# Kernel optimization log

Hardware: AMD Instinct MI355X
Metric: run time of the kernel (lower is better)

## Reference

```python
"""Hybrid parallel-head-group backbone layer for a latent diffusion / flow-matching generator.

Inputs:
  x      (BATCH, SEQ, D_MODEL)     noisy latent tokens, flattened grid (row = t // GRID_W, col = t % GRID_W)
  c      (BATCH, D_MODEL)          per-sample conditioning vector (timestep + pooled condition)
  ctx    (BATCH, CTX_LEN, D_MODEL) context token sequence (un-noised prefix of the same trunk)
  c_ctx  (D_MODEL,)                learned constant modulation vector for context tokens
  per-layer weights stacked over DEPTH.
Output:
  (BATCH, SEQ, D_MODEL) updated latent stream.

Each layer: adaLN-modulated pre-RMSNorm -> one combined input projection whose columns are split
into two head groups: (A) 2-D neighbourhood attention (8x16 clamped window, learned 2-D relative
position bias, axial rotary on latent-latent scores, QK-norm, plus all context keys in the same
softmax) and (B) gated short convolution B * conv3(C * u). Each branch is multiplied by its own
SiLU gate path, outputs are concatenated and mapped by one output projection, then added to the
residual with the adaLN gate.
"""
import jax, jax.numpy as jnp
from jax import lax

D_MODEL = 1024
BATCH = 8
SEQ = 2048
DEPTH = 1

GRID_W = 64
CTX_LEN = 256
D_MIX = D_MODEL
D_ATTN = D_MIX // 2
D_CONV = D_MIX - D_ATTN
HEAD_DIM = 64
N_HEADS = D_ATTN // HEAD_DIM
WIN_H = 8
WIN_W = 16
CONV_K = 3
ROPE_THETA = 10000.0
RMS_EPS = 1e-6
SPLIT_POINTS = (D_ATTN, 2 * D_ATTN, 3 * D_ATTN, 4 * D_ATTN,
                4 * D_ATTN + D_CONV, 4 * D_ATTN + 2 * D_CONV, 4 * D_ATTN + 3 * D_CONV)
D_IN = 4 * D_ATTN + 4 * D_CONV


def rmsnorm(x, g):
    xf = x.astype(jnp.float32)
    y = xf * lax.rsqrt(jnp.mean(xf * xf, axis=-1, keepdims=True) + RMS_EPS)
    return (y * g.astype(jnp.float32)).astype(x.dtype)


def adaln(cond, w_ada, b_ada):
    m = jax.nn.silu(cond) @ w_ada + b_ada
    return jnp.split(m, 3, axis=-1)


def heads(t):
    return t.reshape(*t.shape[:-1], N_HEADS, HEAD_DIM)


def axial_rope(t, n_cols):
    S = t.shape[1]
    nf = HEAD_DIM // 4
    inv = ROPE_THETA ** (-jnp.arange(nf, dtype=jnp.float32) / nf)
    pos = jnp.arange(S, dtype=jnp.int32)
    row = (pos // n_cols).astype(jnp.float32)
    col = (pos % n_cols).astype(jnp.float32)
    ang = jnp.stack([row[:, None] * inv, col[:, None] * inv], axis=1)
    cos = jnp.cos(ang)[:, None, :, None, :]
    sin = jnp.sin(ang)[:, None, :, None, :]
    tf = t.astype(jnp.float32).reshape(*t.shape[:-1], 2, 2, nf)
    rot = jnp.stack([-tf[..., 1, :], tf[..., 0, :]], axis=-2)
    return (tf * cos + rot * sin).reshape(t.shape).astype(t.dtype)


def neighbourhood_attention(q, k, v, kc, vc, rpb):
    Bn, S, H, Dh = q.shape
    rows = S // GRID_W
    wh = min(WIN_H, rows)
    scale = Dh ** -0.5
    q_plain = q.reshape(Bn, rows, GRID_W, H, Dh)
    q_rot = axial_rope(q, GRID_W).reshape(Bn, rows, GRID_W, H, Dh)
    k_rot = axial_rope(k, GRID_W).reshape(Bn, rows, GRID_W, H, Dh)
    v_g = v.reshape(Bn, rows, GRID_W, H, Dh)
    qi = jnp.arange(rows)
    row_start = jnp.clip(qi - wh // 2, 0, rows - wh)
    row_idx = row_start[:, None] + jnp.arange(wh)[None, :]
    k_rows = k_rot[:, row_idx]
    v_rows = v_g[:, row_idx]
    cols = jnp.arange(GRID_W)
    col_start = jnp.clip(cols - WIN_W // 2, 0, GRID_W - WIN_W)
    col_valid = (cols[None, :] >= col_start[:, None]) & (cols[None, :] < col_start[:, None] + WIN_W)
    dr = row_idx - qi[:, None] + (WIN_H - 1)
    dc = jnp.clip(cols[None, :] - cols[:, None] + (WIN_W - 1), 0, 2 * WIN_W - 2)
    bias = rpb[:, dr[:, None, :, None], dc[None, :, None, :]].astype(jnp.float32)
    s_lat = jnp.einsum('biqhd,birkhd->bhiqrk', q_rot, k_rows,
                       preferred_element_type=jnp.float32) * scale + bias
    s_lat = jnp.where(col_valid[:, None, :], s_lat, -jnp.inf)
    s_ctx = jnp.einsum('biqhd,blhd->bhiql', q_plain, kc,
                       preferred_element_type=jnp.float32) * scale
    n_lat = wh * GRID_W
    s = jnp.concatenate([s_lat.reshape(*s_lat.shape[:4], n_lat), s_ctx], axis=-1)
    p = jax.nn.softmax(s, axis=-1).astype(v.dtype)
    p_lat = p[..., :n_lat].reshape(s_lat.shape)
    p_ctx = p[..., n_lat:]
    o = (jnp.einsum('bhiqrk,birkhd->biqhd', p_lat, v_rows)
         + jnp.einsum('bhiql,blhd->biqhd', p_ctx, vc))
    return o.reshape(Bn, S, H * Dh)


def context_attention(qc, kc, vc):
    Bn, L, H, Dh = qc.shape
    s = jnp.einsum('blhd,bmhd->bhlm', qc, kc, preferred_element_type=jnp.float32) * (Dh ** -0.5)
    p = jax.nn.softmax(s, axis=-1).astype(vc.dtype)
    return jnp.einsum('bhlm,bmhd->blhd', p, vc).reshape(Bn, L, H * Dh)


def centred_short_conv(u, w, b):
    L = u.shape[1]
    pad = CONV_K // 2
    up = jnp.pad(u, ((0, 0), (pad, pad), (0, 0)))
    y = b
    for i in range(CONV_K):
        y = y + up[:, i:i + L] * w[i]
    return y


def gated_short_conv(u, bg, cg, zc, conv_w, conv_b):
    return bg * centred_short_conv(cg * u, conv_w, conv_b) * jax.nn.silu(zc)


def hybrid_layer(x, ctx, c, c_ctx, w_ada, b_ada, norm_g, w_in, q_norm_g, k_norm_g,
                 rpb, conv_w, conv_b, w_out, update_ctx):
    shift, scale, gate = adaln(c, w_ada, b_ada)
    shift_c, scale_c, gate_c = adaln(c_ctx, w_ada, b_ada)
    h = rmsnorm(x, norm_g) * (1 + scale[:, None]) + shift[:, None]
    hc = rmsnorm(ctx, norm_g) * (1 + scale_c) + shift_c
    q, k, v, za, u, bg, cg, zc = jnp.split(h @ w_in, SPLIT_POINTS, axis=-1)
    q = rmsnorm(heads(q), q_norm_g)
    k = rmsnorm(heads(k), k_norm_g)
    if update_ctx:
        qc, kc, vc, zac, uc, bgc, cgc, zcc = jnp.split(hc @ w_in, SPLIT_POINTS, axis=-1)
    else:
        kc, vc = jnp.split(hc @ w_in[:, D_ATTN:3 * D_ATTN], 2, axis=-1)
    kc = rmsnorm(heads(kc), k_norm_g)
    vc = heads(vc)
    attn = neighbourhood_attention(q, k, heads(v), kc, vc, rpb) * jax.nn.silu(za)
    conv = gated_short_conv(u, bg, cg, zc, conv_w, conv_b)
    x_new = x + gate[:, None] * (jnp.concatenate([attn, conv], axis=-1) @ w_out)
    if update_ctx:
        qc = rmsnorm(heads(qc), q_norm_g)
        attn_c = context_attention(qc, kc, vc) * jax.nn.silu(zac)
        conv_c = gated_short_conv(uc, bgc, cgc, zcc, conv_w, conv_b)
        ctx_new = ctx + gate_c * (jnp.concatenate([attn_c, conv_c], axis=-1) @ w_out)
    else:
        ctx_new = ctx
    return x_new, ctx_new


def setup_inputs(seed: int = 0) -> dict:
    key = jax.random.key(seed)
    ks = jax.random.split(key, 14)
    f32 = jnp.float32
    x = jax.random.normal(ks[0], (BATCH, SEQ, D_MODEL), f32)
    c = jax.random.normal(ks[1], (BATCH, D_MODEL), f32)
    ctx = jax.random.normal(ks[2], (BATCH, CTX_LEN, D_MODEL), f32)
    c_ctx = jax.random.normal(ks[3], (D_MODEL,), f32)
    w_ada = jax.random.normal(ks[4], (DEPTH, D_MODEL, 3 * D_MODEL), f32) * (0.5 * D_MODEL ** -0.5)
    b_ada = jax.random.normal(ks[5], (DEPTH, 3 * D_MODEL), f32) * 0.01
    norm_g = 1.0 + 0.1 * jax.random.normal(ks[6], (DEPTH, D_MODEL), f32)
    w_in = jax.random.normal(ks[7], (DEPTH, D_MODEL, D_IN), f32) * D_MODEL ** -0.5
    q_norm_g = 1.0 + 0.1 * jax.random.normal(ks[8], (DEPTH, HEAD_DIM), f32)
    k_norm_g = 1.0 + 0.1 * jax.random.normal(ks[9], (DEPTH, HEAD_DIM), f32)
    rpb = 0.1 * jax.random.normal(ks[10], (DEPTH, N_HEADS, 2 * WIN_H - 1, 2 * WIN_W - 1), f32)
    conv_w = jax.random.normal(ks[11], (DEPTH, CONV_K, D_CONV), f32) * CONV_K ** -0.5
    conv_b = 0.01 * jax.random.normal(ks[12], (DEPTH, D_CONV), f32)
    w_out = jax.random.normal(ks[13], (DEPTH, D_MIX, D_MODEL), f32) * D_MIX ** -0.5
    return {"x": x, "c": c, "ctx": ctx, "c_ctx": c_ctx, "w_ada": w_ada, "b_ada": b_ada,
            "norm_g": norm_g, "w_in": w_in, "q_norm_g": q_norm_g, "k_norm_g": k_norm_g,
            "rpb": rpb, "conv_w": conv_w, "conv_b": conv_b, "w_out": w_out}


def reference(x, c, ctx, c_ctx, w_ada, b_ada, norm_g, w_in, q_norm_g, k_norm_g,
              rpb, conv_w, conv_b, w_out):
    for l in range(DEPTH):
        x, ctx = hybrid_layer(x, ctx, c, c_ctx, w_ada[l], b_ada[l], norm_g[l], w_in[l],
                              q_norm_g[l], k_norm_g[l], rpb[l], conv_w[l], conv_b[l], w_out[l],
                              update_ctx=(l < DEPTH - 1))
    return x
```

## Files before the change

kernel.hip:

```cpp
#include <hip/hip_runtime.h>
#include <hip/hip_cooperative_groups.h>
#include <cstdio>
#include <cstdint>
namespace cg = cooperative_groups;

#ifndef N_LAUNCH_MODE
#define N_LAUNCH_MODE 1
#endif

#ifndef PROBE_REP
#define PROBE_REP -1
#endif

#define LAS __attribute__((address_space(3)))
typedef unsigned short bf16_t;
typedef short bf16x8 __attribute__((ext_vector_type(8)));
typedef float f32x4 __attribute__((ext_vector_type(4)));
typedef float f32x2 __attribute__((ext_vector_type(2)));
typedef unsigned u32x4 __attribute__((ext_vector_type(4)));
typedef unsigned u32x2 __attribute__((ext_vector_type(2)));
typedef __bf16 bf16x2_t __attribute__((ext_vector_type(2)));

constexpr int NBATCH = 8, SEQ = 2048, DM = 1024, CTXL = 256, NH = 8, HD = 64;
constexpr int MLAT = NBATCH * SEQ, MCTX = NBATCH * CTXL, MTOT = MLAT + MCTX;
// ... 287 lines not shown
#undef PG8_SB
#undef PG8_STAGE
#undef PG8_LDA
#undef PG8_LDB
#undef PG8_MMA
#undef PG8_WAIT_V
#undef PG8_WAIT_L
#undef PG8_BAR
#undef PG8_SCHED
}

__device__ __forceinline__ int wt_dst_row(int c) {
    if (c < 1024) {
        const int base = c & ~511, local = c & 511, head = local >> 6, d = local & 63;
        const int pnl = head >> 2, wc = head & 3, bj = d >> 5, n = (d >> 4) & 1, f = d & 15, fq = f >> 2, j = f & 3;
        return base + pnl * 256 + 128 * bj + 32 * wc + 8 * fq + 4 * n + j;
    } else if (c < 2048) {
        return c;
    } else {
        const int type = (c - 2048) >> 9, ch = (c - 2048) & 511, ct = ch >> 6, chl = ch & 63;
        const int wc = chl >> 4, fq = (chl >> 2) & 3, j = chl & 3, bj = type >> 1, n = type & 1;
        return 2048 + ct * 256 + 128 * bj + 32 * wc + 8 * fq + 4 * n + j;
    }
}
template <bool PERMUTE>
__device__ __forceinline__ void p0_transpose_item(const float* W, int N, bf16_t* WT, LAS float* scr, int item, int lane) {
    const int nblk = N / 32, kb = item / nblk, nb = item % nblk, k0 = 64 * kb, n0 = 32 * nb;
    const int loff = (lane >> 5) * N + (lane & 31);
#pragma unroll
    for (int hh = 0; hh < 2; ++hh) {
        float tv[16];
#pragma unroll
        for (int i = 0; i < 16; ++i) { const float* wu = W + (size_t)(k0 + 2 * (16 * hh + i)) * N + n0; tv[i] = wu[loff]; }
#pragma unroll
        for (int i = 0; i < 16; ++i) scr[(2 * (16 * hh + i) + (lane >> 5)) * 33 + (lane & 31)] = tv[i];
    }
    asm volatile("s_waitcnt lgkmcnt(0)" ::: "memory");
    const int c = lane & 7;
#pragma unroll
    for (int j = 0; j < 4; ++j) { const int n = (lane >> 3) + 8 * j; const LAS float* s = scr + (8 * c) * 33 + n;
        u32x4 o; o.x = cvtpk(s[0 * 33], s[1 * 33]); o.y = cvtpk(s[2 * 33], s[3 * 33]); o.z = cvtpk(s[4 * 33], s[5 * 33]); o.w = cvtpk(s[6 * 33], s[7 * 33]);
        const int drow = PERMUTE ? wt_dst_row(n0 + n) : (n0 + n);
        *(u32x4*)(WT + (size_t)drow * KDIM + k0 + 8 * c) = o; }
    asm volatile("s_waitcnt lgkmcnt(0)" ::: "memory");
}

__device__ __forceinline__ void phase0(const Params& p, LAS unsigned char* lds) {
    const int tid = threadIdx.x, lane = tid & 63, wave = __builtin_amdgcn_readfirstlane(tid >> 6);
    const int G = gridDim.x;
    LAS float* scr = (LAS float*)(lds + wave * 8704);
    bf16_t* WT = (bf16_t*)(p.ws + WS_WT); bf16_t* WO = (bf16_t*)(p.ws + WS_WO);
    float* ADAP = (float*)(p.ws + WS_ADAP);
    const int gw = wave * G + blockIdx.x, NGW = G * 8;
    constexpr int N_ADA = 1536, N_TIN = (KDIM / 64) * (DIN / 32), N_TOUT = (KDIM / 64) * (DM / 32);
    for (int it = gw; it < N_ADA + N_TIN + N_TOUT; it += NGW) {
        if (it < N_ADA) {
            const int cgp = it % 96, kc = it / 96, col = cgp * 32 + (lane & 31), kh = (lane >> 5) * 32, k0 = kc * 64;
#pragma unroll
            for (int r = 0; r < 9; ++r) { const float v = (r < 8) ? p.c[r * 1024 + k0 + lane] : p.c_ctx[k0 + lane]; scr[r * 64 + lane] = v * (1.0f / (1.0f + __expf(-v))); }
            asm volatile("s_waitcnt lgkmcnt(0)" ::: "memory");
            float a[9];
#pragma unroll
            for (int r = 0; r < 9; ++r) a[r] = 0.f;
            const float* wp = p.w_ada + (size_t)(k0 + kh) * NADA + col;
#pragma unroll 16
            for (int kk = 0; kk < 32; ++kk) {
                const float w = wp[(size_t)kk * NADA];
#pragma unroll
                for (int r = 0; r < 9; ++r) a[r] += scr[r * 64 + kh + kk] * w;
            }
#pragma unroll
            for (int r = 0; r < 9; ++r) { a[r] += __shfl_xor(a[r], 32); if (lane < 32) ADAP[(size_t)(kc * 9 + r) * NADA + col] = a[r]; }
            asm volatile("s_waitcnt lgkmcnt(0)" ::: "memory");
        } else if (it < N_ADA + N_TIN) {
            p0_transpose_item<true>(p.w_in, DIN, WT, scr, it - N_ADA, lane);
        } else {
            p0_transpose_item<false>(p.w_out, DM, WO, scr, it - N_ADA - N_TIN, lane);
        }
    }
    if (blockIdx.x == 0) {
        float* rope = (float*)(p.ws + WS_ROPE);
        if (tid < 16) {
            double inv = 1.0; for (int i = 0; i < tid; ++i) inv *= 0.5623413251903491;
            const double a = (double)(float)inv;
            double s = 0.0, c = 0.0, term = 1.0;
            for (int n = 0; n < 24; ++n) { if ((n & 1) == 0) c += ((n & 2) ? -term : term); else s += ((n & 2) ? -term : term); term *= a / (double)(n + 1); }
            double cp = 1.0, sp = 0.0;
            for (int pos = 0; pos < 64; ++pos) { rope[pos * 16 + tid] = (float)cp; rope[1024 + pos * 16 + tid] = (float)sp; const double cn = cp * c - sp * s, sn = sp * c + cp * s; cp = cn; sp = sn; }
        }
        if (wave == 1) {
            float mq = fabsf(p.q_norm_g[lane]), mk = fabsf(p.k_norm_g[lane]), mr = 0.f;
            for (int i = lane; i < NH * 15 * 31; i += 64) mr = fmaxf(mr, fabsf(p.rpb[i]));
#pragma unroll
            for (int o = 1; o < 64; o <<= 1) { mq = fmaxf(mq, __shfl_xor(mq, o)); mk = fmaxf(mk, __shfl_xor(mk, o)); mr = fmaxf(mr, __shfl_xor(mr, o)); }
            if (lane == 0) *(float*)(p.ws + WS_BND) = (8.0f * mq * mk + mr) * LOG2E;
        }
    }
}

template <int NR>
__device__ __forceinline__ void p1_rows(const float* src0, bf16_t* dst0, const LAS float* mult, const LAS float* shf, int lane) {
    f32x4 v[NR][4];
#pragma unroll
    for (int r = 0; r < NR; ++r)
#pragma unroll
        for (int j = 0; j < 4; ++j) v[r][j] = __builtin_nontemporal_load((const f32x4*)(src0 + (size_t)r * DM) + lane + 64 * j);
#pragma unroll
    for (int r = 0; r < NR; ++r) {
        float s = 0.f;
#pragma unroll
        for (int j = 0; j < 4; ++j) { const f32x4 t = v[r][j] * v[r][j]; s += (t[0] + t[1]) + (t[2] + t[3]); }
        const float rinv = __builtin_amdgcn_rsqf(wave_sum(s) * (1.0f / DM) + RMS_EPS);
        u32x2* o8 = (u32x2*)(dst0 + (size_t)r * DM) + lane;
#pragma unroll
        for (int j = 0; j < 4; ++j) {
            const f32x4 mu = *(const LAS f32x4*)(mult + 4 * lane + 256 * j), sv = *(const LAS f32x4*)(shf + 4 * lane + 256 * j);
            const f32x4 h = v[r][j] * rinv * mu + sv;
            u32x2 w; w.x = cvtpk(h[0], h[1]); w.y = cvtpk(h[2], h[3]); o8[64 * j] = w;
        }
    }
}
__device__ __forceinline__ void phase1(const Params& p, LAS unsigned char* lds) {
    const int tid = threadIdx.x, lane = tid & 63, wave = __builtin_amdgcn_readfirstlane(tid >> 6);
    LAS float* multL = (LAS float*)lds; LAS float* shfL = (LAS float*)(lds + 4096); LAS float* multC = (LAS float*)(lds + 8192); LAS float* shfC = (LAS float*)(lds + 12288);
    const float* ADAP = (const float*)(p.ws + WS_ADAP);
    bf16_t* XN = (bf16_t*)(p.ws + WS_XN); float* GATE = (float*)(p.ws + WS_GATE);
    for (int slot = blockIdx.x; slot < 256; slot += gridDim.x) {
        const int ci = slot >> 5;
        __syncthreads();
        for (int k = tid; k < 1024; k += NTHREADS) {
            float sh = p.b_ada[k], scl = p.b_ada[1024 + k], shc = sh, sclc = scl;
#pragma unroll
            for (int kc = 0; kc < 16; ++kc) {
                sh += ADAP[(size_t)(kc * 9 + ci) * NADA + k]; scl += ADAP[(size_t)(kc * 9 + ci) * NADA + 1024 + k];
                shc += ADAP[(size_t)(kc * 9 + 8) * NADA + k]; sclc += ADAP[(size_t)(kc * 9 + 8) * NADA + 1024 + k];
            }
            const float g = p.norm_g[k];
            multL[k] = g * (1.0f + scl); shfL[k] = sh; multC[k] = g * (1.0f + sclc); shfC[k] = shc;
            if ((slot & 31) == 0) {
                float gt = p.b_ada[2048 + k];
#pragma unroll
                for (int kc = 0; kc < 16; ++kc) gt += ADAP[(size_t)(kc * 9 + ci) * NADA + 2048 + k];
                GATE[ci * DM + k] = gt;
            }
        }
        __syncthreads();
        const size_t r0 = (size_t)slot * 64 + wave * 8;
        p1_rows<4>(p.x + r0 * DM, XN + r0 * DM, multL, shfL, lane);
        p1_rows<4>(p.x + (r0 + 4) * DM, XN + (r0 + 4) * DM, multL, shfL, lane);
        { const size_t rc = (size_t)slot * 8 + wave; p1_rows<1>(p.ctx + rc * DM, XN + ((size_t)MLAT + rc) * DM, multC, shfC, lane); }
    }
}

constexpr int A_CH = 13, A_NS = 6, A_D = 5, A_RING = 32768, A_SLOT = 16384;
__device__ __forceinline__ int swz_k(int key) { return ((key >> 1) & 1) * 2 + ((key >> 3) & 1) * 4; }
__device__ __forceinline__ int swz_v(int d) { return ((d >> 1) & 1) * 2 + ((d >> 2) & 1) * 4; }

__device__ __forceinline__ void glds16(const void* gsrc, unsigned lds_dst) { unsigned keep;
    asm volatile("s_mov_b32 %0, m0\n\ts_mov_b32 m0, %2\n\ts_nop 0\n\tglobal_load_lds_dwordx4 %1, off\n\ts_mov_b32 m0, %0" : "=&s"(keep) : "v"(gsrc), "s"(lds_dst) : "memory"); }

__device__ __forceinline__ void gload16_async(bf16x8& dst, const void* ptr) { asm volatile("global_load_dwordx4 %0, %1, off" : "+v"(dst) : "v"(ptr) : "memory"); }
__device__ __forceinline__ void gload8_async(u32x2& dst, const void* ptr) { asm volatile("global_load_dwordx2 %0, %1, off" : "+v"(dst) : "v"(ptr) : "memory"); }

template <bool LAT>
__device__ __forceinline__ void att_blk(const LAS unsigned char* kc, unsigned ko0, unsigned ko1, const LAS unsigned char* vc, unsigned vo,
                                        const bf16x8 q0, const bf16x8 q1, const LAS float* tb, float B2, unsigned vmask, f32x4 (&o)[4], float& lsum) {
    const bf16x8 k00 = *(const LAS bf16x8*)(kc + ko0), k01 = *(const LAS bf16x8*)(kc + ko1), k10 = *(const LAS bf16x8*)(kc + ko0 + 512), k11 = *(const LAS bf16x8*)(kc + ko1 + 512);
    bf16x8 vf[4];
#pragma unroll
    for (int db = 0; db < 4; ++db) vf[db] = *(const LAS bf16x8*)(vc + vo + db * 2048);
    const f32x4 zero4 = {0.f, 0.f, 0.f, 0.f};
    f32x4 s0 = __builtin_amdgcn_mfma_f32_16x16x32_bf16(k00, q0, zero4, 0, 0, 0); s0 = __builtin_amdgcn_mfma_f32_16x16x32_bf16(k01, q1, s0, 0, 0, 0);
    f32x4 s1 = __builtin_amdgcn_mfma_f32_16x16x32_bf16(k10, q0, zero4, 0, 0, 0); s1 = __builtin_amdgcn_mfma_f32_16x16x32_bf16(k11, q1, s1, 0, 0, 0);
    float pj[8];
#pragma unroll
    for (int j = 0; j < 8; ++j) {
        const float sv = (j < 4 ? s0[j] : s1[j - 4]);
        if (LAT) { const float e = __builtin_amdgcn_exp2f(sv + tb[j]); pj[j] = ((vmask >> j) & 1u) ? e : 0.f; }
        else pj[j] = __builtin_amdgcn_exp2f(sv - B2);
        lsum += pj[j];
    }
    u32x4 pw; pw.x = cvtpk(pj[0], pj[1]); pw.y = cvtpk(pj[2], pj[3]); pw.z = cvtpk(pj[4], pj[5]); pw.w = cvtpk(pj[6], pj[7]);
    const bf16x8 pb = __builtin_bit_cast(bf16x8, pw);
#pragma unroll
    for (int db = 0; db < 4; ++db) o[db] = __builtin_amdgcn_mfma_f32_16x16x32_bf16(vf[db], pb, o[db], 0, 0, 0);
}

__device__ __forceinline__ void phase3(const Params& p, LAS unsigned char* lds) {
    const int tid = threadIdx.x, lane = tid & 63, wave = __builtin_amdgcn_readfirstlane(tid >> 6);
    LAS float* btab = (LAS float*)lds;
    const float B2 = *(const float*)(p.ws + WS_BND);
    for (int idx = tid; idx < NH * 15 * 64; idx += NTHREADS) {
        const int c = idx & 63, hd = idx >> 6; const int dc = min(max(c - 16, 0), 30);
        btab[idx] = p.rpb[hd * 31 + dc] * LOG2E - B2;
    }
    __syncthreads();
    const int G = gridDim.x, x = blockIdx.x & 7, lb = blockIdx.x >> 3, nb = G >> 3;
    const bf16_t* QP = (const bf16_t*)(p.ws + WS_QP); const bf16_t* QR = (const bf16_t*)(p.ws + WS_QR);
    const bf16_t* KR = (const bf16_t*)(p.ws + WS_KR); const bf16_t* KC = (const bf16_t*)(p.ws + WS_KC);
    const bf16_t* VT = (const bf16_t*)(p.ws + WS_VT); const bf16_t* ZA = (const bf16_t*)(p.ws + WS_ZA);
    bf16_t* MIXo = (bf16_t*)(p.ws + WS_MIX);
    const unsigned lds0 = (unsigned)(size_t)lds;
    const int n_items = lb < 128 ? (128 - lb + nb - 1) / nb : 0;
    const int total = n_items * A_CH;
    const int ioff = wave >> 2, qc = wave & 3;
    const int q16 = lane & 15, quad = lane >> 4;
    const int qcol = qc * 16 + q16;
    const int cs = (qc == 0) ? 0 : (qc == 1) ? 8 : (qc == 2) ? 24 : 32;
    const int lo = min(max(qcol - 8, 0), 48);
    const int kcol0 = cs + 8 * quad;
    const int dcb = kcol0 - qcol + 15 + 16;
    unsigned vmask = 0;
#pragma unroll
    for (int j = 0; j < 8; ++j) { const int kc = kcol0 + j; if (kc >= lo && kc < lo + 16) vmask |= (1u << j); }
    const int keyl = cs + 8 * (q16 >> 2) + (q16 & 3), keyc = 8 * (q16 >> 2) + (q16 & 3);
    const unsigned ak0 = keyl * 128 + ((quad ^ swz_k(keyl)) * 16), ak1 = keyl * 128 + (((4 + quad) ^ swz_k(keyl)) * 16);
    const unsigned ck0 = keyc * 128 + ((quad ^ swz_k(keyc)) * 16), ck1 = keyc * 128 + (((4 + quad) ^ swz_k(keyc)) * 16);
    const unsigned av = q16 * 128 + ((((cs >> 3) + quad) ^ swz_v(q16)) * 16);
    const unsigned cv0 = q16 * 128 + ((quad ^ swz_v(q16)) * 16), cv1 = q16 * 128 + (((4 + quad) ^ swz_v(q16)) * 16);
    const int drow = wave * 8 + (lane >> 3), dsl = lane & 7;
    const size_t ksrc_off = (size_t)drow * HD + ((dsl ^ swz_k(drow)) * 8);
    const size_t vsrc_off = (size_t)drow * MTOT + ((dsl ^ swz_v(drow)) * 8);
#define A_ISSUE(seq_) do { const int _n = (seq_) / A_CH, _cj = (seq_) - _n * A_CH, _li = lb + _n * nb, _bh = 8 * x + (_li >> 4), _i0 = 2 * (_li & 15); \
        const int _b = _bh >> 3, _h = _bh & 7, _R0 = min(max(_i0 - 4, 0), 24); const int _slot = (seq_) % A_NS; \
        const bf16_t* _ks; const bf16_t* _vs; \
        if (_cj < 9) { const int _r = min(_R0 + _cj, 31); _ks = KR + ((size_t)_bh * SEQ + _r * 64) * HD + ksrc_off; _vs = VT + (size_t)(_h * HD) * MTOT + _b * SEQ + _r * 64 + vsrc_off; } \
        else { const int _c = _cj - 9; _ks = KC + ((size_t)_bh * CTXL + _c * 64) * HD + ksrc_off; _vs = VT + (size_t)(_h * HD) * MTOT + MLAT + _b * CTXL + _c * 64 + vsrc_off; } \
        glds16(_ks, (unsigned)__builtin_amdgcn_readfirstlane((int)(lds0 + A_RING + _slot * A_SLOT + wave * 1024))); \
        glds16(_vs, (unsigned)__builtin_amdgcn_readfirstlane((int)(lds0 + A_RING + _slot * A_SLOT + 8192 + wave * 1024))); } while (0)
#define A_LOADQ(n_) do { const int _li = lb + (n_) * nb, _bh = 8 * x + (_li >> 4), _i = 2 * (_li & 15) + ioff; \
        const size_t _qo = ((size_t)_bh * SEQ + _i * 64 + qcol) * HD + quad * 8; \
        qr0 = *(const bf16x8*)(QR + _qo); qr1 = *(const bf16x8*)(QR + _qo + 32); qp0 = *(const bf16x8*)(QP + _qo); qp1 = *(const bf16x8*)(QP + _qo + 32); } while (0)
#define A_LOADQ_ASYNC(n_) do { const int _li = lb + (n_) * nb, _bh = 8 * x + (_li >> 4), _i = 2 * (_li & 15) + ioff; \
        const size_t _qo = ((size_t)_bh * SEQ + _i * 64 + qcol) * HD + quad * 8; \
        gload16_async(qn0, QR + _qo); gload16_async(qn1, QR + _qo + 32); gload16_async(qn2, QP + _qo); gload16_async(qn3, QP + _qo + 32); } while (0)
    bf16x8 qr0, qr1, qp0, qp1;
    if (n_items > 0) A_LOADQ(0);
    for (int s = 0; s < A_D && s < total; ++s) A_ISSUE(s);
    f32x4 o[4]; float lsum = 0.f; u32x2 zz[4];
#pragma unroll
    for (int db = 0; db < 4; ++db) { o[db] = (f32x4){0.f, 0.f, 0.f, 0.f}; zz[db] = (u32x2){0u, 0u}; }
    int n = 0, cj = 0;
    for (int seq = 0; seq < total; ++seq) {
        const int rem = total - 1 - seq;
        if (rem >= 4) asm volatile("s_waitcnt vmcnt(8)" ::: "memory");
        else if (rem == 3) asm volatile("s_waitcnt vmcnt(6)" ::: "memory");
        else if (rem == 2) asm volatile("s_waitcnt vmcnt(4)" ::: "memory");
        else if (rem == 1) asm volatile("s_waitcnt vmcnt(2)" ::: "memory");
        else asm volatile("s_waitcnt vmcnt(0)" ::: "memory");
        __builtin_amdgcn_s_barrier();
        asm volatile("" ::: "memory");
        if (seq + A_D < total) A_ISSUE(seq + A_D);
        const int li = lb + n * nb, bh = 8 * x + (li >> 4), i0 = 2 * (li & 15), i = i0 + ioff, b = bh >> 3, h = bh & 7;
        const LAS unsigned char* kc = lds + A_RING + (seq % A_NS) * A_SLOT; const LAS unsigned char* vc = kc + 8192;
        if (cj < 9) {
            const int R0 = min(max(i0 - 4, 0), 24), rowu = R0 + cj, rsw = min(max(i - 4, 0), 24);
            if (rowu >= rsw && rowu < rsw + 8) {
                const int dr = rowu - i + 7;
                att_blk<true>(kc, ak0, ak1, vc, av, qr0, qr1, btab + (h * 15 + dr) * 64 + dcb, B2, vmask, o, lsum);
            }
        } else {
            if (cj == 9) {
                const size_t tokz = (size_t)b * SEQ + i * 64 + qcol;
#pragma unroll
                for (int db = 0; db < 4; ++db) zz[db] = *(const u32x2*)(ZA + tokz * 512 + h * HD + 16 * db + 4 * quad);
            }
            att_blk<false>(kc, ck0, ck1, vc, cv0, qp0, qp1, nullptr, B2, 0u, o, lsum);
            att_blk<false>(kc + 4096, ck0, ck1, vc, cv1, qp0, qp1, nullptr, B2, 0u, o, lsum);
        }
        if (++cj == A_CH) {
            lsum += __shfl_xor(lsum, 16); lsum += __shfl_xor(lsum, 32);
            const float inv = 1.0f / lsum;
            const size_t tok = (size_t)b * SEQ + i * 64 + qcol;
#pragma unroll
            for (int db = 0; db < 4; ++db) {
                const float z0 = __builtin_bit_cast(float, zz[db].x << 16), z1 = __builtin_bit_cast(float, zz[db].x & 0xffff0000u), z2 = __builtin_bit_cast(float, zz[db].y << 16), z3 = __builtin_bit_cast(float, zz[db].y & 0xffff0000u);
                u32x2 w; w.x = cvtpk(o[db][0] * inv * z0, o[db][1] * inv * z1); w.y = cvtpk(o[db][2] * inv * z2, o[db][3] * inv * z3);
                *(u32x2*)(MIXo + tok * DM + h * HD + 16 * db + 4 * quad) = w;
                o[db] = (f32x4){0.f, 0.f, 0.f, 0.f};
            }
            lsum = 0.f; cj = 0; ++n;
            if (n < n_items) A_LOADQ(n);
        }
    }
#undef A_ISSUE
#undef A_LOADQ
#undef A_LOADQ_ASYNC
    __syncthreads();
}
__device__ __forceinline__ void phase3_conv(const Params& p) {
    const int tid = threadIdx.x, G = gridDim.x;
    const bf16_t* CG = (const bf16_t*)(p.ws + WS_CG); bf16_t* MIX = (bf16_t*)(p.ws + WS_MIX);
    const int g = tid & 127, sub = tid >> 7;
    const f32x4 w0 = *(const f32x4*)(p.conv_w + 4 * g), w1 = *(const f32x4*)(p.conv_w + 512 + 4 * g), w2 = *(const f32x4*)(p.conv_w + 1024 + 4 * g), cb = *(const f32x4*)(p.conv_b + 4 * g);
#define LO16(u) __builtin_bit_cast(float, (u) << 16)
#define HI16(u) __builtin_bit_cast(float, (u) & 0xffff0000u)
    for (int chunk = blockIdx.x; chunk < MLAT / 32; chunk += G) {
        const int tok0 = chunk * 32 + sub * 8, t0 = tok0 & (SEQ - 1);
        const bf16_t* src = CG + (size_t)tok0 * 1024 + g * 8;
        u32x4 cur[8]; u32x2 pv = {0u, 0u}, nv = {0u, 0u};
#pragma unroll
        for (int k = 0; k < 8; ++k) cur[k] = *(const u32x4*)(src + (size_t)k * 1024);
        if (t0 > 0) pv = *(const u32x2*)(src - 1024);
        if (t0 + 8 < SEQ) nv = *(const u32x2*)(src + 8 * 1024);
        f32x4 cprev = {LO16(pv.x), HI16(pv.x), LO16(pv.y), HI16(pv.y)};
        f32x4 cc = {LO16(cur[0].x), HI16(cur[0].x), LO16(cur[0].y), HI16(cur[0].y)};
#pragma unroll
        for (int k = 0; k < 8; ++k) {
            const u32x2 nx = (k < 7) ? (u32x2){cur[k < 7 ? k + 1 : 7].x, cur[k < 7 ? k + 1 : 7].y} : nv;
            const f32x4 cn = {LO16(nx.x), HI16(nx.x), LO16(nx.y), HI16(nx.y)};
            const f32x4 gz = {LO16(cur[k].z), HI16(cur[k].z), LO16(cur[k].w), HI16(cur[k].w)};
            const f32x4 y = gz * (cb + w0 * cprev + w1 * cc + w2 * cn);
            u32x2 w; w.x = cvtpk(y[0], y[1]); w.y = cvtpk(y[2], y[3]);
            *(u32x2*)(MIX + (size_t)(tok0 + k) * DM + 512 + 4 * g) = w;
            cprev = cc; cc = cn;
        }
    }
#undef LO16
#undef HI16
}

#define XB_TMO      128
#define XB_XCNT(j)  (256  + 64 * (j))
#define XB_XSUB(j)  (1280 + 64 * (j))
#define XB_XGEN(j)  (2304 + 64 * (j))
#define XB_TOP      3328
#define XB_TOPGEN   3392
#define XCD_BAR_WORDS 3456
#define XB_SPIN_CAP (1u << 18)
__device__ __forceinline__ unsigned xb_ld(unsigned* p)              { return __hip_atomic_load(p, __ATOMIC_RELAXED, __HIP_MEMORY_SCOPE_AGENT); }
__device__ __forceinline__ unsigned xb_add(unsigned* p, unsigned v) { return __hip_atomic_fetch_add(p, v, __ATOMIC_RELAXED, __HIP_MEMORY_SCOPE_AGENT); }
__device__ __forceinline__ unsigned xb_xcc_id() { return (unsigned)__builtin_amdgcn_s_getreg((3 << 11) | 20) & 0xFu; }
#define XB_SPIN(cond, bar) do { unsigned _sp = 0; while (cond) { __builtin_amdgcn_s_sleep(1); \
    if ((++_sp & 255u) == 0u) { if (xb_ld(&(bar)[XB_TMO])) break; if (_sp > XB_SPIN_CAP) { atomicAdd(&(bar)[XB_TMO], 1u); break; } } } } while (0)
struct XcdBarrier { unsigned* bar; unsigned x; volatile LAS unsigned* st; };
__device__ __forceinline__ XcdBarrier xcd_barrier_post(unsigned* bar, volatile LAS unsigned* st) {
    XcdBarrier b; b.bar = bar; b.x = xb_xcc_id(); b.st = st;
    if (threadIdx.x == 0) (void)xb_add(&bar[XB_XCNT(b.x)], 1u);
    return b;
}
__device__ __forceinline__ void xcd_barrier_complete(unsigned* bar, unsigned x, unsigned& nloc, unsigned& nx) {
    const unsigned G = gridDim.x * gridDim.y * gridDim.z;
    unsigned sum, cnt, mine, sp = 0u;
    for (;;) {
        sum = 0u; cnt = 0u; mine = 0u;
#pragma unroll
        for (unsigned j = 0; j < 16; ++j) { const unsigned c = xb_ld(&bar[XB_XCNT(j)]); sum += c; cnt += (c > 0u) ? 1u : 0u; mine = (j == x) ? c : mine; }
        if (sum == G) break;
        __builtin_amdgcn_s_sleep(1);
        if ((++sp & 255u) == 0u) { if (xb_ld(&bar[XB_TMO])) break; if (sp > XB_SPIN_CAP) { atomicAdd(&bar[XB_TMO], 1u); break; } }
    }
    nloc = mine > 0u ? mine : 1u; nx = cnt > 0u ? cnt : 1u;
}
__device__ __forceinline__ void xcd_barrier(const XcdBarrier& b) {
    asm volatile("s_waitcnt vmcnt(0)" ::: "memory");
    __syncthreads();
    if (threadIdx.x == 0) {
        unsigned* bar = b.bar;
        __builtin_amdgcn_s_waitcnt(0);
        unsigned nloc = b.st[0], nx = b.st[1];
        if (nloc == 0u) { xcd_barrier_complete(bar, b.x, nloc, nx); b.st[0] = nloc; b.st[1] = nx; }
        const unsigned old = xb_add(&bar[XB_XSUB(b.x)], 1u);
        const unsigned gen = old / nloc;
        if (old + 1u == (gen + 1u) * nloc) {
            __builtin_amdgcn_fence(__ATOMIC_RELEASE, "agent");
            asm volatile("s_waitcnt vmcnt(0)" ::: "memory");
            const unsigned og = xb_add(&bar[XB_TOP], 1u);
            const unsigned tg = og / nx;
            if (og + 1u == (tg + 1u) * nx) xb_add(&bar[XB_TOPGEN], 1u);
            else XB_SPIN(xb_ld(&bar[XB_TOPGEN]) == tg, bar);
            __builtin_amdgcn_fence(__ATOMIC_ACQUIRE, "agent");
            xb_add(&bar[XB_XGEN(b.x)], 1u);
            asm volatile("s_waitcnt vmcnt(0)" ::: "memory");
        } else {
            XB_SPIN(xb_ld(&bar[XB_XGEN(b.x)]) == gen, bar);
            __builtin_amdgcn_fence(__ATOMIC_ACQUIRE, "agent");
            asm volatile("s_waitcnt vmcnt(0)" ::: "memory");
        }
    }
    __syncthreads();
}

__global__ void __launch_bounds__(NTHREADS, 2) fwd_megakernel(Params p) {
    extern __shared__ __attribute__((aligned(16))) unsigned char lds_raw[];
    LAS unsigned char* lds = (LAS unsigned char*)lds_raw;
    cg::grid_group grid = cg::this_grid();
    if (threadIdx.x < 16) ((LAS unsigned*)(lds + LDS_MISC))[threadIdx.x] = 0u;
    __syncthreads();
    XcdBarrier xbar = xcd_barrier_post((unsigned*)(p.ws + WS_BAR), (volatile LAS unsigned*)(lds + LDS_MISC));
    if (p.ph_lo < 0) grid.sync();
#define GSYNC() xcd_barrier(xbar)
    const int lo = p.ph_lo, hi = p.ph_hi;
    const int x = blockIdx.x & 7, lb = blockIdx.x >> 3, nb = gridDim.x >> 3;
    EpiCtx E;
    E.QP = (bf16_t*)(p.ws + WS_QP); E.QR = (bf16_t*)(p.ws + WS_QR); E.KR = (bf16_t*)(p.ws + WS_KR); E.KC = (bf16_t*)(p.ws + WS_KC);
    E.VT = (bf16_t*)(p.ws + WS_VT); E.ZA = (bf16_t*)(p.ws + WS_ZA); E.CG = (bf16_t*)(p.ws + WS_CG);
    E.gq = p.q_norm_g; E.gk = p.k_norm_g; E.rope = (const float*)(p.ws + WS_ROPE);
    E.x = p.x; E.gate = (const float*)(p.ws + WS_GATE); E.out = p.out;
#define IN(k) (lo <= (k) && (k) < hi)
#define SEAM(k) do { if (IN(k) && IN((k) + 1)) GSYNC(); } while (0)
#define REP(k, ...) do { if (IN(k)) { __VA_ARGS__; if (PROBE_REP == (k)) { GSYNC(); __VA_ARGS__; } } } while (0)
    REP(0, phase0(p, lds));
    SEAM(0);
    REP(1, phase1(p, lds));
    SEAM(1);
    REP(2, { SchedP2 S{x, lb, nb, (const char*)(p.ws + WS_XN), (const char*)(p.ws + WS_WT)}; gemm_phase<2>(lds, S, E); });
    SEAM(2);
    REP(3, phase3(p, lds));
    if (IN(3)) { phase3_conv(p); if (PROBE_REP == 31) { GSYNC(); phase3_conv(p); } }
    SEAM(3);
    REP(4, { SchedP4 S{x, lb, nb, (const char*)(p.ws + WS_MIX), (const char*)(p.ws + WS_WO)}; gemm_phase<4>(lds, S, E); });
#undef REP
    if (PROBE_REP == 99) { GSYNC(); GSYNC(); GSYNC(); GSYNC(); }
#undef IN
#undef SEAM
}

extern "C" void kernel_launch(void* const* d_in, const int* in_sizes, int n_in, void* d_out, int out_size, void* d_ws, size_t ws_size, hipStream_t stream) {
    static int grid = 0;
    if (grid == 0) {
        int dev = 0, cus = 0, per_cu = 0;
        hipGetDevice(&dev);
        hipDeviceGetAttribute(&cus, hipDeviceAttributeMultiprocessorCount, dev);
        if (hipFuncSetAttribute((const void*)fwd_megakernel, hipFuncAttributeMaxDynamicSharedMemorySize, LDS_BYTES) != hipSuccess) { fprintf(stderr, "hipFuncSetAttribute failed\n"); grid = -1; return; }
        hipOccupancyMaxActiveBlocksPerMultiprocessor(&per_cu, (const void*)fwd_megakernel, NTHREADS, LDS_BYTES);
        if (per_cu < 1) { fprintf(stderr, "occupancy query says %d blocks per CU\n", per_cu); grid = -1; return; }
        grid = cus;
        grid -= grid % 8;
        if (n_in != 14 || ws_size < WS_END || grid < 8) { fprintf(stderr, "unexpected problem geometry\n"); grid = -1; return; }
    }
    if (grid < 0) return;
    Params p{};
    p.x = (const float*)d_in[0]; p.c = (const float*)d_in[1]; p.ctx = (const float*)d_in[2]; p.c_ctx = (const float*)d_in[3];
    p.w_ada = (const float*)d_in[4]; p.b_ada = (const float*)d_in[5]; p.norm_g = (const float*)d_in[6]; p.w_in = (const float*)d_in[7];
    p.q_norm_g = (const float*)d_in[8]; p.k_norm_g = (const float*)d_in[9]; p.rpb = (const float*)d_in[10]; p.conv_w = (const float*)d_in[11];
    p.conv_b = (const float*)d_in[12]; p.w_out = (const float*)d_in[13];
    p.out = (float*)d_out; p.ws = (unsigned char*)d_ws;
    if (hipMemsetAsync((char*)d_ws + WS_BAR, 0, BAR_BYTES, stream) != hipSuccess) { fprintf(stderr, "memset of barrier words failed\n"); return; }
#if N_LAUNCH_MODE == 1
    p.ph_lo = 0; p.ph_hi = 5;
// ... 11 lines not shown
```

Baseline: 360.3 us.

## Process four query rows per attention work item with two column groups per wave

Each attention work item in the cooperative-kernel attention phase now covers four query image rows instead of two. Each wave handles two 16-column query groups, and the block streams 11 latent key rows plus the context chunks per item. Every K/V chunk loaded into LDS therefore serves twice as many queries, which cuts global-to-LDS traffic and the number of barrier steps per query. In exchange, register pressure rises (doubled accumulators and Q fragments), there are half as many work items to spread across blocks, and the halo fraction drops. The relative-bias table fill is also rewritten to batch its global loads before the LDS stores.

```diff
diff --git a/kernel.hip b/kernel.hip
--- a/kernel.hip
+++ b/kernel.hip
@@ -463,7 +463,6 @@
     }
 }
 
-constexpr int A_CH = 13, A_NS = 6, A_D = 5, A_RING = 32768, A_SLOT = 16384;
 __device__ __forceinline__ int swz_k(int key) { return ((key >> 1) & 1) * 2 + ((key >> 3) & 1) * 4; }
 __device__ __forceinline__ int swz_v(int d) { return ((d >> 1) & 1) * 2 + ((d >> 2) & 1) * 4; }
 
@@ -497,13 +496,33 @@
     for (int db = 0; db < 4; ++db) o[db] = __builtin_amdgcn_mfma_f32_16x16x32_bf16(vf[db], pb, o[db], 0, 0, 0);
 }
 
+struct QcConst { int qcol, dcb; unsigned vmask, ak0, ak1, av; };
+__device__ __forceinline__ QcConst make_qc(int qc, int q16, int quad) {
+    QcConst c;
+    c.qcol = qc * 16 + q16;
+    const int cs = (qc == 0) ? 0 : (qc == 1) ? 8 : (qc == 2) ? 24 : 32;
+    const int lo = min(max(c.qcol - 8, 0), 48);
+    const int kcol0 = cs + 8 * quad;
+    c.dcb = kcol0 - c.qcol + 15 + 16;
+    c.vmask = 0;
+#pragma unroll
+    for (int j = 0; j < 8; ++j) { const int kc = kcol0 + j; if (kc >= lo && kc < lo + 16) c.vmask |= (1u << j); }
+    const int keyl = cs + 8 * (q16 >> 2) + (q16 & 3);
+    c.ak0 = keyl * 128 + ((quad ^ swz_k(keyl)) * 16); c.ak1 = keyl * 128 + (((4 + quad) ^ swz_k(keyl)) * 16);
+    c.av = q16 * 128 + ((((cs >> 3) + quad) ^ swz_v(q16)) * 16);
+    return c;
+}
+constexpr int A_CH = 15, A_LAT = 11, A_NS = 6, A_D = 5, A_RING = 32768, A_SLOT = 16384;
 __device__ __forceinline__ void phase3(const Params& p, LAS unsigned char* lds) {
     const int tid = threadIdx.x, lane = tid & 63, wave = __builtin_amdgcn_readfirstlane(tid >> 6);
     LAS float* btab = (LAS float*)lds;
     const float B2 = *(const float*)(p.ws + WS_BND);
-    for (int idx = tid; idx < NH * 15 * 64; idx += NTHREADS) {
-        const int c = idx & 63, hd = idx >> 6; const int dc = min(max(c - 16, 0), 30);
-        btab[idx] = p.rpb[hd * 31 + dc] * LOG2E - B2;
+    {
+        float rv[15];
+#pragma unroll
+        for (int k = 0; k < 15; ++k) { const int idx = tid + k * NTHREADS, c = idx & 63, hd = idx >> 6; const int dc = min(max(c - 16, 0), 30); rv[k] = p.rpb[hd * 31 + dc]; }
+#pragma unroll
+        for (int k = 0; k < 15; ++k) btab[tid + k * NTHREADS] = rv[k] * LOG2E - B2;
     }
     __syncthreads();
     const int G = gridDim.x, x = blockIdx.x & 7, lb = blockIdx.x >> 3, nb = G >> 3;
@@ -512,45 +531,34 @@
     const bf16_t* VT = (const bf16_t*)(p.ws + WS_VT); const bf16_t* ZA = (const bf16_t*)(p.ws + WS_ZA);
     bf16_t* MIXo = (bf16_t*)(p.ws + WS_MIX);
     const unsigned lds0 = (unsigned)(size_t)lds;
-    const int n_items = lb < 128 ? (128 - lb + nb - 1) / nb : 0;
+    const int n_items = lb < 64 ? (64 - lb + nb - 1) / nb : 0;
     const int total = n_items * A_CH;
-    const int ioff = wave >> 2, qc = wave & 3;
+    const int irow = wave >> 1, qcp = wave & 1;
     const int q16 = lane & 15, quad = lane >> 4;
-    const int qcol = qc * 16 + q16;
-    const int cs = (qc == 0) ? 0 : (qc == 1) ? 8 : (qc == 2) ? 24 : 32;
-    const int lo = min(max(qcol - 8, 0), 48);
-    const int kcol0 = cs + 8 * quad;
-    const int dcb = kcol0 - qcol + 15 + 16;
-    unsigned vmask = 0;
-#pragma unroll
-    for (int j = 0; j < 8; ++j) { const int kc = kcol0 + j; if (kc >= lo && kc < lo + 16) vmask |= (1u << j); }
-    const int keyl = cs + 8 * (q16 >> 2) + (q16 & 3), keyc = 8 * (q16 >> 2) + (q16 & 3);
-    const unsigned ak0 = keyl * 128 + ((quad ^ swz_k(keyl)) * 16), ak1 = keyl * 128 + (((4 + quad) ^ swz_k(keyl)) * 16);
+    const QcConst cA = make_qc(2 * qcp, q16, quad), cB = make_qc(2 * qcp + 1, q16, quad);
+    const int keyc = 8 * (q16 >> 2) + (q16 & 3);
     const unsigned ck0 = keyc * 128 + ((quad ^ swz_k(keyc)) * 16), ck1 = keyc * 128 + (((4 + quad) ^ swz_k(keyc)) * 16);
-    const unsigned av = q16 * 128 + ((((cs >> 3) + quad) ^ swz_v(q16)) * 16);
     const unsigned cv0 = q16 * 128 + ((quad ^ swz_v(q16)) * 16), cv1 = q16 * 128 + (((4 + quad) ^ swz_v(q16)) * 16);
     const int drow = wave * 8 + (lane >> 3), dsl = lane & 7;
     const size_t ksrc_off = (size_t)drow * HD + ((dsl ^ swz_k(drow)) * 8);
     const size_t vsrc_off = (size_t)drow * MTOT + ((dsl ^ swz_v(drow)) * 8);
-#define A_ISSUE(seq_) do { const int _n = (seq_) / A_CH, _cj = (seq_) - _n * A_CH, _li = lb + _n * nb, _bh = 8 * x + (_li >> 4), _i0 = 2 * (_li & 15); \
+#define A_ISSUE(seq_) do { const int _n = (seq_) / A_CH, _cj = (seq_) - _n * A_CH, _li = lb + _n * nb, _bh = 8 * x + (_li >> 3), _i0 = 4 * (_li & 7); \
         const int _b = _bh >> 3, _h = _bh & 7, _R0 = min(max(_i0 - 4, 0), 24); const int _slot = (seq_) % A_NS; \
         const bf16_t* _ks; const bf16_t* _vs; \
-        if (_cj < 9) { const int _r = min(_R0 + _cj, 31); _ks = KR + ((size_t)_bh * SEQ + _r * 64) * HD + ksrc_off; _vs = VT + (size_t)(_h * HD) * MTOT + _b * SEQ + _r * 64 + vsrc_off; } \
-        else { const int _c = _cj - 9; _ks = KC + ((size_t)_bh * CTXL + _c * 64) * HD + ksrc_off; _vs = VT + (size_t)(_h * HD) * MTOT + MLAT + _b * CTXL + _c * 64 + vsrc_off; } \
+        if (_cj < A_LAT) { const int _r = min(_R0 + _cj, 31); _ks = KR + ((size_t)_bh * SEQ + _r * 64) * HD + ksrc_off; _vs = VT + (size_t)(_h * HD) * MTOT + _b * SEQ + _r * 64 + vsrc_off; } \
+        else { const int _c = _cj - A_LAT; _ks = KC + ((size_t)_bh * CTXL + _c * 64) * HD + ksrc_off; _vs = VT + (size_t)(_h * HD) * MTOT + MLAT + _b * CTXL + _c * 64 + vsrc_off; } \
         glds16(_ks, (unsigned)__builtin_amdgcn_readfirstlane((int)(lds0 + A_RING + _slot * A_SLOT + wave * 1024))); \
         glds16(_vs, (unsigned)__builtin_amdgcn_readfirstlane((int)(lds0 + A_RING + _slot * A_SLOT + 8192 + wave * 1024))); } while (0)
-#define A_LOADQ(n_) do { const int _li = lb + (n_) * nb, _bh = 8 * x + (_li >> 4), _i = 2 * (_li & 15) + ioff; \
-        const size_t _qo = ((size_t)_bh * SEQ + _i * 64 + qcol) * HD + quad * 8; \
-        qr0 = *(const bf16x8*)(QR + _qo); qr1 = *(const bf16x8*)(QR + _qo + 32); qp0 = *(const bf16x8*)(QP + _qo); qp1 = *(const bf16x8*)(QP + _qo + 32); } while (0)
-#define A_LOADQ_ASYNC(n_) do { const int _li = lb + (n_) * nb, _bh = 8 * x + (_li >> 4), _i = 2 * (_li & 15) + ioff; \
-        const size_t _qo = ((size_t)_bh * SEQ + _i * 64 + qcol) * HD + quad * 8; \
-        gload16_async(qn0, QR + _qo); gload16_async(qn1, QR + _qo + 32); gload16_async(qn2, QP + _qo); gload16_async(qn3, QP + _qo + 32); } while (0)
-    bf16x8 qr0, qr1, qp0, qp1;
+#define A_LOADQ(n_) do { const int _li = lb + (n_) * nb, _bh = 8 * x + (_li >> 3), _i = 4 * (_li & 7) + irow; \
+        const size_t _qa = ((size_t)_bh * SEQ + _i * 64 + cA.qcol) * HD + quad * 8, _qb = ((size_t)_bh * SEQ + _i * 64 + cB.qcol) * HD + quad * 8; \
+        qrA0 = *(const bf16x8*)(QR + _qa); qrA1 = *(const bf16x8*)(QR + _qa + 32); qpA0 = *(const bf16x8*)(QP + _qa); qpA1 = *(const bf16x8*)(QP + _qa + 32); \
+        qrB0 = *(const bf16x8*)(QR + _qb); qrB1 = *(const bf16x8*)(QR + _qb + 32); qpB0 = *(const bf16x8*)(QP + _qb); qpB1 = *(const bf16x8*)(QP + _qb + 32); } while (0)
+    bf16x8 qrA0, qrA1, qpA0, qpA1, qrB0, qrB1, qpB0, qpB1;
     if (n_items > 0) A_LOADQ(0);
     for (int s = 0; s < A_D && s < total; ++s) A_ISSUE(s);
-    f32x4 o[4]; float lsum = 0.f; u32x2 zz[4];
-#pragma unroll
-    for (int db = 0; db < 4; ++db) { o[db] = (f32x4){0.f, 0.f, 0.f, 0.f}; zz[db] = (u32x2){0u, 0u}; }
+    f32x4 oA[4], oB[4]; float lsA = 0.f, lsB = 0.f; u32x2 zA[4], zB[4];
+#pragma unroll
+    for (int db = 0; db < 4; ++db) { oA[db] = (f32x4){0.f, 0.f, 0.f, 0.f}; oB[db] = (f32x4){0.f, 0.f, 0.f, 0.f}; zA[db] = (u32x2){0u, 0u}; zB[db] = (u32x2){0u, 0u}; }
     int n = 0, cj = 0;
     for (int seq = 0; seq < total; ++seq) {
         const int rem = total - 1 - seq;
@@ -562,41 +570,46 @@
         __builtin_amdgcn_s_barrier();
         asm volatile("" ::: "memory");
         if (seq + A_D < total) A_ISSUE(seq + A_D);
-        const int li = lb + n * nb, bh = 8 * x + (li >> 4), i0 = 2 * (li & 15), i = i0 + ioff, b = bh >> 3, h = bh & 7;
+        const int li = lb + n * nb, bh = 8 * x + (li >> 3), i0 = 4 * (li & 7), i = i0 + irow, b = bh >> 3, h = bh & 7;
         const LAS unsigned char* kc = lds + A_RING + (seq % A_NS) * A_SLOT; const LAS unsigned char* vc = kc + 8192;
-        if (cj < 9) {
+        if (cj < A_LAT) {
             const int R0 = min(max(i0 - 4, 0), 24), rowu = R0 + cj, rsw = min(max(i - 4, 0), 24);
             if (rowu >= rsw && rowu < rsw + 8) {
                 const int dr = rowu - i + 7;
-                att_blk<true>(kc, ak0, ak1, vc, av, qr0, qr1, btab + (h * 15 + dr) * 64 + dcb, B2, vmask, o, lsum);
+                const LAS float* tb = btab + (h * 15 + dr) * 64;
+                att_blk<true>(kc, cA.ak0, cA.ak1, vc, cA.av, qrA0, qrA1, tb + cA.dcb, B2, cA.vmask, oA, lsA);
+                att_blk<true>(kc, cB.ak0, cB.ak1, vc, cB.av, qrB0, qrB1, tb + cB.dcb, B2, cB.vmask, oB, lsB);
             }
         } else {
-            if (cj == 9) {
-                const size_t tokz = (size_t)b * SEQ + i * 64 + qcol;
-#pragma unroll
-                for (int db = 0; db < 4; ++db) zz[db] = *(const u32x2*)(ZA + tokz * 512 + h * HD + 16 * db + 4 * quad);
+            if (cj == A_LAT) {
+                const size_t tokz = (size_t)b * SEQ + i * 64;
+#pragma unroll
+                for (int db = 0; db < 4; ++db) { zA[db] = *(const u32x2*)(ZA + (tokz + cA.qcol) * 512 + h * HD + 16 * db + 4 * quad); zB[db] = *(const u32x2*)(ZA + (tokz + cB.qcol) * 512 + h * HD + 16 * db + 4 * quad); }
             }
-            att_blk<false>(kc, ck0, ck1, vc, cv0, qp0, qp1, nullptr, B2, 0u, o, lsum);
-            att_blk<false>(kc + 4096, ck0, ck1, vc, cv1, qp0, qp1, nullptr, B2, 0u, o, lsum);
+            att_blk<false>(kc, ck0, ck1, vc, cv0, qpA0, qpA1, nullptr, B2, 0u, oA, lsA);
+            att_blk<false>(kc, ck0, ck1, vc, cv0, qpB0, qpB1, nullptr, B2, 0u, oB, lsB);
+            att_blk<false>(kc + 4096, ck0, ck1, vc, cv1, qpA0, qpA1, nullptr, B2, 0u, oA, lsA);
+            att_blk<false>(kc + 4096, ck0, ck1, vc, cv1, qpB0, qpB1, nullptr, B2, 0u, oB, lsB);
         }
         if (++cj == A_CH) {
-            lsum += __shfl_xor(lsum, 16); lsum += __shfl_xor(lsum, 32);
-            const float inv = 1.0f / lsum;
-            const size_t tok = (size_t)b * SEQ + i * 64 + qcol;
+            lsA += __shfl_xor(lsA, 16); lsA += __shfl_xor(lsA, 32); lsB += __shfl_xor(lsB, 16); lsB += __shfl_xor(lsB, 32);
+            const float invA = 1.0f / lsA, invB = 1.0f / lsB;
+            const size_t tok = (size_t)b * SEQ + i * 64;
 #pragma unroll
             for (int db = 0; db < 4; ++db) {
-                const float z0 = __builtin_bit_cast(float, zz[db].x << 16), z1 = __builtin_bit_cast(float, zz[db].x & 0xffff0000u), z2 = __builtin_bit_cast(float, zz[db].y << 16), z3 = __builtin_bit_cast(float, zz[db].y & 0xffff0000u);
-                u32x2 w; w.x = cvtpk(o[db][0] * inv * z0, o[db][1] * inv * z1); w.y = cvtpk(o[db][2] * inv * z2, o[db][3] * inv * z3);
-                *(u32x2*)(MIXo + tok * DM + h * HD + 16 * db + 4 * quad) = w;
-                o[db] = (f32x4){0.f, 0.f, 0.f, 0.f};
+                { const float z0 = __builtin_bit_cast(float, zA[db].x << 16), z1 = __builtin_bit_cast(float, zA[db].x & 0xffff0000u), z2 = __builtin_bit_cast(float, zA[db].y << 16), z3 = __builtin_bit_cast(float, zA[db].y & 0xffff0000u);
+                  u32x2 w; w.x = cvtpk(oA[db][0] * invA * z0, oA[db][1] * invA * z1); w.y = cvtpk(oA[db][2] * invA * z2, oA[db][3] * invA * z3);
+                  *(u32x2*)(MIXo + (tok + cA.qcol) * DM + h * HD + 16 * db + 4 * quad) = w; oA[db] = (f32x4){0.f, 0.f, 0.f, 0.f}; }
+                { const float z0 = __builtin_bit_cast(float, zB[db].x << 16), z1 = __builtin_bit_cast(float, zB[db].x & 0xffff0000u), z2 = __builtin_bit_cast(float, zB[db].y << 16), z3 = __builtin_bit_cast(float, zB[db].y & 0xffff0000u);
+                  u32x2 w; w.x = cvtpk(oB[db][0] * invB * z0, oB[db][1] * invB * z1); w.y = cvtpk(oB[db][2] * invB * z2, oB[db][3] * invB * z3);
+                  *(u32x2*)(MIXo + (tok + cB.qcol) * DM + h * HD + 16 * db + 4 * quad) = w; oB[db] = (f32x4){0.f, 0.f, 0.f, 0.f}; }
             }
-            lsum = 0.f; cj = 0; ++n;
+            lsA = 0.f; lsB = 0.f; cj = 0; ++n;
             if (n < n_items) A_LOADQ(n);
         }
     }
 #undef A_ISSUE
 #undef A_LOADQ
-#undef A_LOADQ_ASYNC
     __syncthreads();
 }
 __device__ __forceinline__ void phase3_conv(const Params& p) {
```

Result: faster. 348.1 us (-3.4%).
